# Kernel optimization log

Hardware: AMD Instinct MI355X
Metric: run time of the kernel (lower is better)

Reference implementation:

```python
import jax, jax.numpy as jnp
from jax import lax
import numpy as np

D_MODEL = 1024
BATCH = 8
SEQ = 2048
DEPTH = 2
DEC_BATCH = 128
DEC_SEQ = 8

N_META = 16
N_MIXERS = 2
N_GDN_LAYERS = (DEPTH + 1) // 2
N_RWKV_LAYERS = DEPTH // 2
GDN_QK_HEADS = 8
GDN_V_HEADS = 16
GDN_HEAD_K = 128
GDN_HEAD_V = 128
GDN_KEY_DIM = GDN_QK_HEADS * GDN_HEAD_K
GDN_VALUE_DIM = GDN_V_HEADS * GDN_HEAD_V
GDN_CONV_DIM = 2 * GDN_KEY_DIM + GDN_VALUE_DIM
GDN_IN_DIM = GDN_CONV_DIM + GDN_VALUE_DIM + 2 * GDN_V_HEADS
CONV_W = 4
CHUNK = 64
RWKV_HEAD = 64
RWKV_HEADS = D_MODEL // RWKV_HEAD
DECAY_LORA = 64
A_LORA = 64
RMS_EPS = 1e-6
GN_EPS = 64e-5


def rmsnorm(x, w):
    xf = x.astype(jnp.float32)
    return xf * lax.rsqrt(jnp.mean(xf * xf, -1, keepdims=True) + RMS_EPS) * w.astype(jnp.float32)


def l2norm(x, eps=1e-6):
    return x * lax.rsqrt(jnp.sum(x * x, -1, keepdims=True) + eps)


def causal_conv(u, buf, w):
    T = u.shape[1]
    up = jnp.concatenate([buf.astype(u.dtype), u], 1)
    y = up[:, 0:T] * w[:, 0]
    for j in range(1, CONV_W):
        y = y + up[:, j:j + T] * w[:, j]
    return jax.nn.silu(y), up[:, up.shape[1] - (CONV_W - 1):]


def gdn_chunked(q, k, v, g, beta, S0, chunk):
    B, T, H, DK = q.shape
    DV = v.shape[-1]
    n = T // chunk

    def blocks(t):
        t = t.reshape((B, n, chunk) + t.shape[2:])
        return t.transpose((1, 0, 3, 2) + tuple(range(4, t.ndim)))

    q, k, v, g, beta = blocks(q), blocks(k), blocks(v), blocks(g), blocks(beta)
    gc = jnp.cumsum(g, axis=-1)
    causal = jnp.tril(jnp.ones((chunk, chunk), bool))
    strict = jnp.tril(jnp.ones((chunk, chunk), bool), -1)
    decay = jnp.exp(jnp.where(causal, gc[..., :, None] - gc[..., None, :], -jnp.inf))
    kb = k * beta[..., None]
    vb = v * beta[..., None]
    L = jnp.where(strict, jnp.einsum('nbhik,nbhjk->nbhij', kb, k) * decay, 0.0)
    A = L + jnp.eye(chunk, dtype=L.dtype)
    rhs = jnp.concatenate([vb, kb * jnp.exp(gc)[..., None]], -1)
    sol = lax.linalg.triangular_solve(A, rhs, left_side=True, lower=True, unit_diagonal=True)
    u, wk = sol[..., :DV], sol[..., DV:]
    attn = jnp.einsum('nbhik,nbhjk->nbhij', q, k) * decay
    g_last = gc[..., -1]
    k_dec = k * jnp.exp(g_last[..., None] - gc)[..., None]
    q_dec = q * jnp.exp(gc)[..., None]

    def step(S, inp):
        u_c, w_c, a_c, qd_c, kd_c, gl_c = inp
        v_new = u_c - jnp.einsum('bhck,bhkv->bhcv', w_c, S)
        o = jnp.einsum('bhck,bhkv->bhcv', qd_c, S) + jnp.einsum('bhij,bhjv->bhiv', a_c, v_new)
        S = S * jnp.exp(gl_c)[..., None, None] + jnp.einsum('bhck,bhcv->bhkv', kd_c, v_new)
        return S, o

    S, o = lax.scan(step, S0.astype(jnp.float32), (u, wk, attn, q_dec, k_dec, g_last))
    return o.transpose(1, 0, 3, 2, 4).reshape(B, T, H, DV), S


def gdn_mixer(xn, S0, conv_buf, w_in, conv_w, a_log, dt_bias, gn_w, w_out, segments):
    B, T, _ = xn.shape
    proj = xn @ w_in
    c1 = GDN_CONV_DIM
    c2 = c1 + GDN_VALUE_DIM
    c3 = c2 + GDN_V_HEADS
    qkv, z, b, a = proj[..., :c1], proj[..., c1:c2], proj[..., c2:c3], proj[..., c3:]
    qkv, new_buf = causal_conv(qkv, conv_buf, conv_w)
    rep = GDN_V_HEADS // GDN_QK_HEADS
    q = jnp.repeat(l2norm(qkv[..., :GDN_KEY_DIM].reshape(B, T, GDN_QK_HEADS, GDN_HEAD_K)), rep, axis=2) * (GDN_HEAD_K ** -0.5)
    k = jnp.repeat(l2norm(qkv[..., GDN_KEY_DIM:2 * GDN_KEY_DIM].reshape(B, T, GDN_QK_HEADS, GDN_HEAD_K)), rep, axis=2)
    v = qkv[..., 2 * GDN_KEY_DIM:].reshape(B, T, GDN_V_HEADS, GDN_HEAD_V)
    beta = jax.nn.sigmoid(b)
    g = -jnp.exp(a_log.astype(jnp.float32)) * jax.nn.softplus(a + dt_bias)
    S = S0
    outs = []
    start = 0
    for length, chunk in segments:
        o_seg, S = gdn_chunked(q[:, start:start + length], k[:, start:start + length], v[:, start:start + length],
                               g[:, start:start + length], beta[:, start:start + length], S, chunk)
        outs.append(o_seg)
        start += length
    o = jnp.concatenate(outs, 1)
    o = rmsnorm(o, gn_w) * jax.nn.silu(z.reshape(B, T, GDN_V_HEADS, GDN_HEAD_V))
    return o.reshape(B, T, GDN_VALUE_DIM) @ w_out, S, new_buf


def rwkv_mixer(xn, S0, shift_prev, mu, w_rkvz, w0, w1, w2, a0, a1, a2, k_k, k_a, r_k, lnx_w, lnx_b, w_o):
    B, T, D = xn.shape
    H, N = RWKV_HEADS, RWKV_HEAD
    xprev = jnp.concatenate([shift_prev[:, None].astype(jnp.float32), xn[:, :-1]], 1)
    xx = xprev - xn
    xs = xn[None] + xx[None] * mu[:, None, None, :]
    rkvz = jnp.einsum('sbtd,sde->sbte', xs[:4], w_rkvz)
    r, k, v, z = rkvz[0], rkvz[1], rkvz[2], rkvz[3]
    w = -jax.nn.softplus(-(w0 + jnp.tanh(xs[4] @ w1) @ w2)) - 0.5
    a = jax.nn.sigmoid(a0 + (xs[5] @ a1) @ a2)
    kk = l2norm((k * k_k).reshape(B, T, H, N))
    k = k * (1.0 + (a - 1.0) * k_a)
    decay = jnp.exp(-jnp.exp(w))
    hs = lambda t: t.reshape(B, T, H, N)
    r_h, k_h, v_h, a_h, d_h = hs(r), hs(k), hs(v), hs(a), hs(decay)
    b_h = kk * a_h
    tm = lambda t: t.transpose(1, 0, 2, 3)

    def step(S, inp):
        r_t, k_t, v_t, d_t, kk_t, b_t = inp
        S = (S * d_t[:, :, None, :]
             + jnp.einsum('bhvk,bhk->bhv', S, -kk_t)[..., None] * b_t[:, :, None, :]
             + v_t[..., None] * k_t[:, :, None, :])
        return S, jnp.einsum('bhvk,bhk->bhv', S, r_t)

    S, y = lax.scan(step, S0.astype(jnp.float32), (tm(r_h), tm(k_h), tm(v_h), tm(d_h), tm(kk), tm(b_h)))
    y = y.transpose(1, 0, 2, 3)
    mean = jnp.mean(y, -1, keepdims=True)
    var = jnp.mean(jnp.square(y - mean), -1, keepdims=True)
    y = (y - mean) * lax.rsqrt(var + GN_EPS) * lnx_w.reshape(H, N) + lnx_b.reshape(H, N)
    y = y + jnp.sum(r_h * k_h * r_k, -1, keepdims=True) * v_h
    y = y.reshape(B, T, D) * jax.nn.silu(z)
    return y @ w_o, S, xn[:, -1]


def trunk(x, gdn_S, gdn_conv, rwkv_S, rwkv_shift, norm_w, final_norm_w, gdn_p, rwkv_p, segments):
    new_gdn_S, new_gdn_conv, new_rwkv_S, new_rwkv_shift = [], [], [], []
    for i in range(DEPTH):
        xn = rmsnorm(x, norm_w[i])
        j = i // N_MIXERS
        if i % N_MIXERS == 0:
            out, S, buf = gdn_mixer(xn, gdn_S[j], gdn_conv[j], *[p[j] for p in gdn_p], segments)
            new_gdn_S.append(S)
            new_gdn_conv.append(buf)
        else:
            out, S, sh = rwkv_mixer(xn, rwkv_S[j], rwkv_shift[j], *[p[j] for p in rwkv_p])
            new_rwkv_S.append(S)
            new_rwkv_shift.append(sh)
        x = x + out.astype(x.dtype)
    y = rmsnorm(x, final_norm_w).astype(x.dtype)
    return y, jnp.stack(new_gdn_S), jnp.stack(new_gdn_conv), jnp.stack(new_rwkv_S), jnp.stack(new_rwkv_shift)


def setup_inputs(seed: int = 0) -> dict:
    key = jax.random.key(seed)
    ks = jax.random.split(key, 32)
    nrm = jax.random.normal
    uni = jax.random.uniform
    D = D_MODEL
    NA, NB = N_GDN_LAYERS, N_RWKV_LAYERS
    dt = jnp.exp(uni(ks[12], (NA, GDN_V_HEADS), minval=float(np.log(1e-3)), maxval=float(np.log(1e-1))))
    return {
        'x_prompt': nrm(ks[0], (BATCH, SEQ, D)),
        'x_sample': nrm(ks[1], (DEC_BATCH, DEC_SEQ, D)),
        'state_gdn': 0.05 * nrm(ks[2], (NA, DEC_BATCH, GDN_V_HEADS, GDN_HEAD_K, GDN_HEAD_V)),
        'state_gdn_conv': nrm(ks[3], (NA, DEC_BATCH, CONV_W - 1, GDN_CONV_DIM)),
        'state_rwkv': 0.1 * nrm(ks[4], (NB, DEC_BATCH, RWKV_HEADS, RWKV_HEAD, RWKV_HEAD)),
        'state_rwkv_shift': nrm(ks[5], (NB, DEC_BATCH, D)),
        'meta_tokens': nrm(ks[6], (N_META, D)),
        'norm_w': 1.0 + 0.01 * nrm(ks[7], (DEPTH, D)),
        'final_norm_w': 1.0 + 0.01 * nrm(ks[8], (D,)),
        'gdn_w_in': nrm(ks[9], (NA, D, GDN_IN_DIM)) * D ** -0.5,
        'gdn_conv_w': nrm(ks[10], (NA, GDN_CONV_DIM, CONV_W)) * CONV_W ** -0.5,
        'gdn_a_log': jnp.log(uni(ks[11], (NA, GDN_V_HEADS), minval=1.0, maxval=16.0)),
        'gdn_dt_bias': dt + jnp.log(-jnp.expm1(-dt)),
        'gdn_norm_w': 1.0 + 0.01 * nrm(ks[13], (NA, GDN_HEAD_V)),
        'gdn_w_out': nrm(ks[14], (NA, GDN_VALUE_DIM, D)) * GDN_VALUE_DIM ** -0.5,
        'rwkv_mu': uni(ks[15], (NB, 6, D)),
        'rwkv_w_rkvz': nrm(ks[16], (NB, 4, D, D)) * D ** -0.5,
        'rwkv_w0': uni(ks[17], (NB, D), minval=-6.0, maxval=-1.0),
        'rwkv_w1': 0.1 * nrm(ks[18], (NB, D, DECAY_LORA)) * D ** -0.5,
        'rwkv_w2': 0.1 * nrm(ks[19], (NB, DECAY_LORA, D)) * DECAY_LORA ** -0.5,
        'rwkv_a0': 0.1 * nrm(ks[20], (NB, D)),
        'rwkv_a1': nrm(ks[21], (NB, D, A_LORA)) * D ** -0.5,
        'rwkv_a2': 0.1 * nrm(ks[22], (NB, A_LORA, D)) * A_LORA ** -0.5,
        'rwkv_k_k': 0.85 + 0.05 * nrm(ks[23], (NB, D)),
        'rwkv_k_a': 1.0 + 0.05 * nrm(ks[24], (NB, D)),
        'rwkv_r_k': 0.1 * nrm(ks[25], (NB, RWKV_HEADS, RWKV_HEAD)),
        'rwkv_lnx_w': 1.0 + 0.01 * nrm(ks[26], (NB, D)),
        'rwkv_lnx_b': 0.01 * nrm(ks[27], (NB, D)),
        'rwkv_w_o': nrm(ks[28], (NB, D, D)) * D ** -0.5,
    }


def reference(x_prompt, x_sample, state_gdn, state_gdn_conv, state_rwkv, state_rwkv_shift,
              meta_tokens, norm_w, final_norm_w,
              gdn_w_in, gdn_conv_w, gdn_a_log, gdn_dt_bias, gdn_norm_w, gdn_w_out,
              rwkv_mu, rwkv_w_rkvz, rwkv_w0, rwkv_w1, rwkv_w2, rwkv_a0, rwkv_a1, rwkv_a2,
              rwkv_k_k, rwkv_k_a, rwkv_r_k, rwkv_lnx_w, rwkv_lnx_b, rwkv_w_o):
    gdn_p = (gdn_w_in, gdn_conv_w, gdn_a_log, gdn_dt_bias, gdn_norm_w, gdn_w_out)
    rwkv_p = (rwkv_mu, rwkv_w_rkvz, rwkv_w0, rwkv_w1, rwkv_w2, rwkv_a0, rwkv_a1, rwkv_a2,
              rwkv_k_k, rwkv_k_a, rwkv_r_k, rwkv_lnx_w, rwkv_lnx_b, rwkv_w_o)
    f32 = jnp.float32
    Bp, Tp, _ = x_prompt.shape
    meta = jnp.broadcast_to(meta_tokens.astype(x_prompt.dtype)[None], (Bp, N_META, D_MODEL))
    xp = jnp.concatenate([meta, x_prompt], 1)
    z_gdn = jnp.zeros((N_GDN_LAYERS, Bp, GDN_V_HEADS, GDN_HEAD_K, GDN_HEAD_V), f32)
    z_conv = jnp.zeros((N_GDN_LAYERS, Bp, CONV_W - 1, GDN_CONV_DIM), f32)
    z_rwkv = jnp.zeros((N_RWKV_LAYERS, Bp, RWKV_HEADS, RWKV_HEAD, RWKV_HEAD), f32)
    z_shift = jnp.zeros((N_RWKV_LAYERS, Bp, D_MODEL), f32)
    y_p, p_gdn, p_gdn_conv, p_rwkv, p_rwkv_shift = trunk(
# ... rest of the reference not shown
```

## Files before the change

kernel.hip:

```cpp
#include <hip/hip_runtime.h>
#include <hip/hip_cooperative_groups.h>
#include <cstdio>
#include <cstring>
namespace cg = cooperative_groups;

#ifndef MK_COOP
#define MK_COOP 1
#endif

typedef _Float16 h16;
typedef _Float16 h16x8 __attribute__((ext_vector_type(8)));
typedef _Float16 h16x4 __attribute__((ext_vector_type(4)));
typedef _Float16 h16x2 __attribute__((ext_vector_type(2)));
typedef float f32x4 __attribute__((ext_vector_type(4)));
typedef float f32x2 __attribute__((ext_vector_type(2)));

namespace pg8 {
#define PG8_LAS __attribute__((address_space(3)))
constexpr int BM = 256, BK = 64, HALF = 128, HTB = HALF * BK * 2, STAGE_BYTES = 8 * HTB, NXCD = 8, WGM = 8;
__host__ __device__ __forceinline__ int lds_byte(int r, int c) { const int st = (r >> 4) * 2 + (c >> 5), rr = r & 15, cc = c & 31, ob = rr * 64 + cc * 2; return st * 1024 + (ob ^ (((ob >> 9) & 1) << 5)); }
__host__ __device__ __forceinline__ void stage_rc(int b, int& R, int& C) { const int st = b / 1024, sb = b % 1024, swz = sb ^ (((sb >> 9) & 1) << 5); R = (st >> 1) * 16 + swz / 64; C = (st & 1) * 32 + (swz % 64) / 2; }
__host__ __device__ __forceinline__ int perm32(int rho) { const int n = rho >> 4, i = rho & 15; return 8 * (i >> 2) + 4 * n + (i & 3); }
struct Unit { int pm, pn; };
struct Gemm { const h16* A; const h16* Bt; int M, N, K; };
// ... 143 lines not shown
constexpr size_t WS_END = WS_BAR + 16384;
constexpr int NCH = 33, NITEM = 128 * NCH;
constexpr size_t O_YP = 0, O_YS = 16777216, O_PG = 17825792, O_PGC = 19922944, O_PR = 20021248, O_PRS = 20545536, O_SG = 20553728, O_SGC = 54108160, O_SR = 55681024, O_SRS = 64069632;

struct TJob { const float* src; h16* dst; int srcK, srcN, dst_ld, row0, nrows, col0, ncols, tile0; };
struct Args {
    const float* in[29];
    float* out; unsigned char* ws;
    int ph_lo, ph_hi;
};
constexpr int NTILES_PREP = 3648;
enum { I_XP = 0, I_XS, I_SG, I_SGC, I_SR, I_SRS, I_META, I_NW, I_FNW, I_WIN, I_CW, I_ALOG, I_DTB, I_GNW, I_WOUT, I_MU, I_WRKVZ, I_W0, I_W1, I_W2, I_A0, I_A1, I_A2, I_KK, I_KA, I_RK, I_LNW, I_LNB, I_WO };

__device__ __forceinline__ float wave_sum(float v) {
#pragma unroll
    for (int o = 32; o > 0; o >>= 1) v += __shfl_xor(v, o);
    return v;
}
#define DPP_ADD(x, ctrl) ((x) + __builtin_bit_cast(float, __builtin_amdgcn_update_dpp(0, __builtin_bit_cast(int, (x)), (ctrl), 0xF, 0xF, true)))
__device__ __forceinline__ float red8(float x) { x = DPP_ADD(x, 0xB1); x = DPP_ADD(x, 0x4E); x = DPP_ADD(x, 0x141); return x; }
__device__ __forceinline__ float red16(float x) { x = DPP_ADD(x, 0xB1); x = DPP_ADD(x, 0x4E); x = DPP_ADD(x, 0x141); x = DPP_ADD(x, 0x140); return x; }
__device__ __forceinline__ float wsum(float x) { x = red16(x); x += __shfl_xor(x, 16); x += __shfl_xor(x, 32); return x; }
__device__ __forceinline__ float sq4(const f32x4 v) { return v[0] * v[0] + v[1] * v[1] + v[2] * v[2] + v[3] * v[3]; }
__device__ __forceinline__ float sigmoidf_(float x) { return 1.0f / (1.0f + expf(-x)); }
__device__ __forceinline__ float siluf_(float x) { return x / (1.0f + expf(-x)); }
__device__ __forceinline__ float softplusf_(float x) { return x > 20.0f ? x : log1pf(expf(x)); }
__device__ __forceinline__ void row_bt(int r, int& b, int& t, bool& samp) {
    if (r < NPR) { b = r / TP; t = r - b * TP; samp = false; } else { const int q = r - NPR; b = q >> 3; t = q & 7; samp = true; }
}
__device__ __forceinline__ const float* xrow(const Args& a, int r) {
    if (r < NPR) { const int b = r / TP, t = r - b * TP; return t < 16 ? a.in[I_META] + (size_t)t * DM : a.in[I_XP] + ((size_t)b * 2048 + (t - 16)) * DM; }
    return a.in[I_XS] + (size_t)(r - NPR) * DM;
}
__device__ __forceinline__ h16x8 pack8(const f32x4 v0, const f32x4 v1) {
    h16x8 w; w[0] = (h16)v0[0]; w[1] = (h16)v0[1]; w[2] = (h16)v0[2]; w[3] = (h16)v0[3]; w[4] = (h16)v1[0]; w[5] = (h16)v1[1]; w[6] = (h16)v1[2]; w[7] = (h16)v1[3]; return w;
}


#define XB_TMO      128
#define XB_XCNT(j)  (256  + 64 * (j))
#define XB_XSUB(j)  (1280 + 64 * (j))
#define XB_XGEN(j)  (2304 + 64 * (j))
#define XB_TOP      3328
#define XB_TOPGEN   3392
#define XCD_BAR_WORDS 3456
#define XB_SPIN_CAP (1u << 20)
__device__ __forceinline__ unsigned xb_ld(unsigned* p)              { return __hip_atomic_load(p, __ATOMIC_RELAXED, __HIP_MEMORY_SCOPE_AGENT); }
__device__ __forceinline__ unsigned xb_add(unsigned* p, unsigned v) { return __hip_atomic_fetch_add(p, v, __ATOMIC_RELAXED, __HIP_MEMORY_SCOPE_AGENT); }
__device__ __forceinline__ unsigned xb_xcc_id() { return (unsigned)__builtin_amdgcn_s_getreg((3 << 11) | 20) & 0xFu; }
// ... 270 lines not shown
    const int stt = tid >> 6, sp = tid & 63;
    for (int it = 256 + blockIdx.x; it < 256 + 4096; it += gridDim.x) {
        const bool samp = it >= 256; const int q = samp ? it - 256 : it;
        const int seq = q >> 1, vhalf = q & 1, b = seq >> 4, hv = seq & 15, hq = hv >> 1;
        const int T = samp ? 8 : TP, row0 = samp ? NPR + b * 8 : b * TP;
        const int v = vhalf * 64 + vl;
        float S[16];
        if (samp) { const float* spp = a.in[I_SG] + ((size_t)(b * 16 + hv) * 128 + kq * 16) * 128 + v;
#pragma unroll
            for (int i = 0; i < 16; ++i) S[i] = spp[(size_t)i * 128]; }
        else {
#pragma unroll
            for (int i = 0; i < 16; ++i) S[i] = 0.f; }
        h16x4 pqk; h16 pv; float pg = 0.f, pb = 0.f;
        { const h16* rp = qkv + (size_t)(row0 + stt) * 4096;
          pqk = *(const h16x4*)(rp + (sp < 32 ? hq * 128 + sp * 4 : 1024 + hq * 128 + (sp - 32) * 4)); pv = rp[2048 + hv * 128 + vhalf * 64 + sp];
          if (tid < 8) { pb = gb[(size_t)(row0 + tid) * 32 + hv]; pg = gb[(size_t)(row0 + tid) * 32 + 16 + hv]; } }
        __syncthreads();
        int cur = 0;
        for (int t0 = 0; t0 < T; t0 += 8) {
            float* Lb = ldsf + cur * 2576;
            *(f32x4*)(Lb + (sp < 32 ? 0 : 1024) + stt * 128 + (sp & 31) * 4) = (f32x4){(float)pqk[0], (float)pqk[1], (float)pqk[2], (float)pqk[3]};
            Lb[2048 + stt * 64 + sp] = (float)pv;
            if (tid < 8) { Lb[2560 + tid] = expf(pg); Lb[2568 + tid] = pb; }
            __syncthreads();
            if (t0 + 8 < T) { const h16* rp = qkv + (size_t)(row0 + t0 + 8 + stt) * 4096;
                pqk = *(const h16x4*)(rp + (sp < 32 ? hq * 128 + sp * 4 : 1024 + hq * 128 + (sp - 32) * 4)); pv = rp[2048 + hv * 128 + vhalf * 64 + sp];
                if (tid < 8) { pb = gb[(size_t)(row0 + t0 + 8 + tid) * 32 + hv]; pg = gb[(size_t)(row0 + t0 + 8 + tid) * 32 + 16 + hv]; } }
#pragma unroll 2
            for (int tt = 0; tt < 8; ++tt) {
                const float al = Lb[2560 + tt], be = Lb[2568 + tt], vv = Lb[2048 + tt * 64 + vl];
                const f32x4* kp = (const f32x4*)(Lb + 1024 + tt * 128 + kq * 16); const f32x4* qp = (const f32x4*)(Lb + tt * 128 + kq * 16);
                float kr[16];
                float dot = 0.f;
#pragma unroll
                for (int i = 0; i < 4; ++i) { const f32x4 kv = kp[i]; kr[4 * i] = kv[0]; kr[4 * i + 1] = kv[1]; kr[4 * i + 2] = kv[2]; kr[4 * i + 3] = kv[3]; }
#pragma unroll
                for (int i = 0; i < 16; ++i) dot += kr[i] * S[i];
                dot = red8(dot);
                const float c = be * (vv - al * dot);
                float od = 0.f;
#pragma unroll
                for (int i = 0; i < 4; ++i) { const f32x4 qv = qp[i];
#pragma unroll
                    for (int j = 0; j < 4; ++j) { const float s = al * S[4 * i + j] + kr[4 * i + j] * c; S[4 * i + j] = s; od += qv[j] * s; } }
                od = red8(od);
                if (kq == 0) obuf[(size_t)(row0 + t0 + tt) * 2048 + hv * 128 + v] = (h16)od;
// ... 35 lines not shown
#pragma unroll
            for (int j4 = 0; j4 < 16; ++j4) { const f32x4 g4 = *(const f32x4*)(gs + 4 * j4);
#pragma unroll
                for (int jj = 0; jj < 4; ++jj) sgc += (4 * j4 + jj <= ht) ? g4[jj] : 0.f; }
            gcs[ht] = sgc; if (valid) GC[(size_t)itm * 64 + ht] = sgc; }
        __syncthreads();
        if (valid) {
            float gci[4], bei[4];
#pragma unroll
            for (int r = 0; r < 4; ++r) { gci[r] = gcs[16 * ib + 4 * lq + r]; bei[r] = bs[16 * ib + 4 * lq + r]; }
#pragma unroll
            for (int jb = 0; jb < 4; ++jb) {
                h16* aqp = AQ + (size_t)itm * 4096 + (size_t)(16 * ib + 4 * lq) * 64 + 16 * jb + lr;
                if (jb > ib) {
#pragma unroll
                    for (int r = 0; r < 4; ++r) aqp[r * 64] = (h16)0.f;
                } else {
                    f32x4 ckk = (f32x4){0.f, 0.f, 0.f, 0.f}, cqk = (f32x4){0.f, 0.f, 0.f, 0.f};
#pragma unroll
                    for (int ks = 0; ks < 4; ++ks) {
                        ckk = __builtin_amdgcn_mfma_f32_16x16x32_f16(ak[ks], kf[jb][ks], ckk, 0, 0, 0); cqk = __builtin_amdgcn_mfma_f32_16x16x32_f16(aq[ks], kf[jb][ks], cqk, 0, 0, 0); }
                    const int j = 16 * jb + lr; const float gcj = gcs[j];
#pragma unroll
                    for (int r = 0; r < 4; ++r) { const int i = 16 * ib + 4 * lq + r; const float dec = expf(gci[r] - gcj);
                        Am[i * 64 + j] = (j < i) ? bei[r] * ckk[r] * dec : 0.f;
                        aqp[r * 64] = (h16)((j <= i) ? cqk[r] * dec : 0.f); }
                }
            }
        }
        __syncthreads();
        if (valid) {
            float x[64];
            if (ht < 128) {
#pragma unroll
                for (int i = 0; i < 64; ++i) x[i] = (float)xr[i >> 1][i & 1] * bs[i]; }
            else {
#pragma unroll
                for (int i = 0; i < 64; ++i) x[i] = (float)xr[i >> 1][i & 1] * bs[i] * expf(gcs[i]); }
            {
                f32x4 ab0[8], ab1[8];
#define SUB_LOAD(dst, i, c) do { _Pragma("unroll") for (int v_ = 0; v_ < 8; ++v_) if (32 * (c) + 4 * v_ < (i)) dst[v_] = *(const f32x4*)(Am + (i) * 64 + 32 * (c) + 4 * v_); } while (0)
#define SUB_FMA(src, i, c) do { _Pragma("unroll") for (int v_ = 0; v_ < 8; ++v_) { const int j_ = 32 * (c) + 4 * v_; \
                    if (j_ < (i))     a0 = __builtin_fmaf(src[v_][0], x[j_], a0); if (j_ + 1 < (i)) a1 = __builtin_fmaf(src[v_][1], x[j_ + 1], a1); \
                    if (j_ + 2 < (i)) a2 = __builtin_fmaf(src[v_][2], x[j_ + 2], a2); if (j_ + 3 < (i)) a3 = __builtin_fmaf(src[v_][3], x[j_ + 3], a3); } } while (0)
                SUB_LOAD(ab0, 1, 0);
#pragma unroll
                for (int i = 1; i < 33; i += 2) {
                    { float a0 = 0.f, a1 = 0.f, a2 = 0.f, a3 = 0.f; SUB_LOAD(ab1, i + 1, 0); __builtin_amdgcn_sched_barrier(0); SUB_FMA(ab0, i, 0); x[i] -= (a0 + a1) + (a2 + a3); }
                    { float a0 = 0.f, a1 = 0.f, a2 = 0.f, a3 = 0.f; SUB_LOAD(ab0, i + 2, 0); __builtin_amdgcn_sched_barrier(0); SUB_FMA(ab1, i + 1, 0); x[i + 1] -= (a0 + a1) + (a2 + a3); }
                }
#pragma unroll
                for (int i = 33; i < 64; ++i) {
                    float a0 = 0.f, a1 = 0.f, a2 = 0.f, a3 = 0.f;
                    SUB_LOAD(ab1, i, 1); __builtin_amdgcn_sched_barrier(0); SUB_FMA(ab0, i, 0);
                    if (i + 1 < 64) SUB_LOAD(ab0, i + 1, 0);
                    __builtin_amdgcn_sched_barrier(0); SUB_FMA(ab1, i, 1);
                    x[i] -= (a0 + a1) + (a2 + a3);
                }
#undef SUB_LOAD
#undef SUB_FMA
            }
// ... 30 lines not shown
        h16x8 wf[4], qf[4], af[2], ks0, ks1; h16x4 ut[2]; f32x4 gcr; float gl;
        const int si = tid >> 3, skg = tid & 7;
#define GDN_LOAD(c) do { const int itm_ = seq * NCH + (c); const int rowb_ = b * TP + 64 * (c); \
            _Pragma("unroll") for (int ks = 0; ks < 4; ++ks) { wf[ks] = *(const h16x8*)(WW + (size_t)itm_ * 8192 + (size_t)(16 * ib + lr) * 128 + 32 * ks + 8 * lq); \
                qf[ks] = *(const h16x8*)(qkv + (size_t)(rowb_ + 16 * ib + lr) * 4096 + hq * 128 + 32 * ks + 8 * lq); } \
            _Pragma("unroll") for (int k2 = 0; k2 < 2; ++k2) af[k2] = *(const h16x8*)(AQ + (size_t)itm_ * 4096 + (size_t)(16 * ib + lr) * 64 + 32 * k2 + 8 * lq); \
            _Pragma("unroll") for (int vt = 0; vt < 2; ++vt) ut[vt] = *(const h16x4*)(UT + (size_t)itm_ * 8192 + (size_t)(v0 + 16 * (2 * vp + vt) + lr) * 64 + 16 * ib + 4 * lq); \
            gcr = *(const f32x4*)(GC + (size_t)itm_ * 64 + 16 * ib + 4 * lq); gl = GC[(size_t)itm_ * 64 + 63]; \
            { const h16* kp_ = qkv + (size_t)(rowb_ + si) * 4096 + 1024 + hq * 128 + 16 * skg; ks0 = *(const h16x8*)kp_; ks1 = *(const h16x8*)(kp_ + 8); } } while (0)
        GDN_LOAD(0);
        for (int c = 0; c < NCH; ++c) {
            const int rowb = b * TP + 64 * c, nval = (TP - 64 * c) < 64 ? (TP - 64 * c) : 64;
            __syncthreads();
#pragma unroll
            for (int jj = 0; jj < 8; ++jj) { kT[(16 * skg + jj) * 72 + si] = ks0[jj]; kT[(16 * skg + 8 + jj) * 72 + si] = ks1[jj]; }
            f32x4 c1[2], c2[2];
#pragma unroll
            for (int vt = 0; vt < 2; ++vt) { c1[vt] = (f32x4){0.f, 0.f, 0.f, 0.f}; c2[vt] = (f32x4){0.f, 0.f, 0.f, 0.f}; }
#pragma unroll
            for (int vt = 0; vt < 2; ++vt)
#pragma unroll
                for (int ks = 0; ks < 4; ++ks) { const h16x8 bf = *(const h16x8*)(ST + (16 * (2 * vp + vt) + lr) * 136 + 32 * ks + 8 * lq);
                    c1[vt] = __builtin_amdgcn_mfma_f32_16x16x32_f16(wf[ks], bf, c1[vt], 0, 0, 0); c2[vt] = __builtin_amdgcn_mfma_f32_16x16x32_f16(qf[ks], bf, c2[vt], 0, 0, 0); }
            const float egl = expf(gl);
            f32x4 eg, es;
#pragma unroll
            for (int r = 0; r < 4; ++r) { eg[r] = expf(gcr[r]); es[r] = expf(gl - gcr[r]); }
#pragma unroll
            for (int vt = 0; vt < 2; ++vt) { h16x4 vn, vs;
#pragma unroll
                for (int r = 0; r < 4; ++r) { const float x = (float)ut[vt][r] - c1[vt][r]; vn[r] = (h16)x; vs[r] = (h16)(x * es[r]); }
                *(h16x4*)(vnT + (16 * (2 * vp + vt) + lr) * 72 + 16 * ib + 4 * lq) = vn; *(h16x4*)(vsT + (16 * (2 * vp + vt) + lr) * 72 + 16 * ib + 4 * lq) = vs; }
            const h16x8 afc0 = af[0], afc1 = af[1];
            __syncthreads();
            if (c + 1 < NCH) GDN_LOAD(c + 1);
#pragma unroll
            for (int vt = 0; vt < 2; ++vt) {
                f32x4 c3 = (f32x4){0.f, 0.f, 0.f, 0.f};
                c3 = __builtin_amdgcn_mfma_f32_16x16x32_f16(afc0, *(const h16x8*)(vnT + (16 * (2 * vp + vt) + lr) * 72 + 8 * lq), c3, 0, 0, 0);
                c3 = __builtin_amdgcn_mfma_f32_16x16x32_f16(afc1, *(const h16x8*)(vnT + (16 * (2 * vp + vt) + lr) * 72 + 32 + 8 * lq), c3, 0, 0, 0);
#pragma unroll
                for (int r = 0; r < 4; ++r) { const int i = 16 * ib + 4 * lq + r;
                    if (i < nval) obuf[(size_t)(rowb + i) * 2048 + hv * 128 + v0 + 16 * (2 * vp + vt) + lr] = (h16)(eg[r] * c2[vt][r] + c3[r]); }
            }
            const h16x8 ka0 = *(const h16x8*)(kT + (16 * wid + lr) * 72 + 8 * lq), ka1 = *(const h16x8*)(kT + (16 * wid + lr) * 72 + 32 + 8 * lq);
#pragma unroll
            for (int vt = 0; vt < 4; ++vt) {
                Sacc[vt] = Sacc[vt] * egl;
                Sacc[vt] = __builtin_amdgcn_mfma_f32_16x16x32_f16(ka0, *(const h16x8*)(vsT + (16 * vt + lr) * 72 + 8 * lq), Sacc[vt], 0, 0, 0);
                Sacc[vt] = __builtin_amdgcn_mfma_f32_16x16x32_f16(ka1, *(const h16x8*)(vsT + (16 * vt + lr) * 72 + 32 + 8 * lq), Sacc[vt], 0, 0, 0);
// ... 78 lines not shown
    }
}

__device__ __forceinline__ void phase_rwkv_prep(const Args& a) {
    const int lane = threadIdx.x & 63, wid = threadIdx.x >> 6;
    h16* rkvz = (h16*)(a.ws + WS_RKVZ); const h16* lo = (const h16*)(a.ws + WS_LOUT);
    float* dbuf = (float*)(a.ws + WS_DB); h16* kkb = (h16*)(a.ws + WS_KKB); h16* bbb = (h16*)(a.ws + WS_BBB); float* rkb = (float*)(a.ws + WS_RK); h16* k2b = (h16*)(a.ws + WS_K2);
    float pw0[2][8], pa0[2][8], pkk[2][8], pka[2][8], prk[2][8];
#pragma unroll
    for (int j = 0; j < 2; ++j)
#pragma unroll
        for (int i = 0; i < 8; ++i) { const int c = j * 512 + lane * 8 + i; pw0[j][i] = a.in[I_W0][c]; pa0[j][i] = a.in[I_A0][c]; pkk[j][i] = a.in[I_KK][c]; pka[j][i] = a.in[I_KA][c]; prk[j][i] = a.in[I_RK][c]; }
    for (int row = blockIdx.x * 8 + wid; row < NR; row += gridDim.x * 8) {
        h16x8 r[2], k[2], wl[2], al[2];
#pragma unroll
        for (int j = 0; j < 2; ++j) { const size_t e = (size_t)row * 1024 + j * 512 + lane * 8; const size_t e2 = (size_t)row * 2048 + j * 512 + lane * 8;
            r[j] = *(const h16x8*)(rkvz + e); k[j] = *(const h16x8*)(rkvz + (size_t)MP * 1024 + e); wl[j] = *(const h16x8*)(lo + e2); al[j] = *(const h16x8*)(lo + e2 + 1024); }
#pragma unroll
        for (int j = 0; j < 2; ++j) {
            float kkv[8], aa[8], dd[8]; h16x8 k2o; float ss = 0.f, rk = 0.f;
#pragma unroll
            for (int i = 0; i < 8; ++i) {
                const float w = -softplusf_(-(pw0[j][i] + (float)wl[j][i])) - 0.5f;
                dd[i] = expf(-expf(w));
                aa[i] = sigmoidf_(pa0[j][i] + (float)al[j][i]);
                const float kf = (float)k[j][i];
                kkv[i] = kf * pkk[j][i]; ss += kkv[i] * kkv[i];
                const float k2 = kf * (1.0f + (aa[i] - 1.0f) * pka[j][i]);
                rk += (float)r[j][i] * k2 * prk[j][i];
                k2o[i] = (h16)k2;
            }
            ss = red8(ss); rk = red8(rk);
            const float inv = rsqrtf(ss + 1e-6f);
            h16x8 kko, bbo;
#pragma unroll
            for (int i = 0; i < 8; ++i) { const float kk = kkv[i] * inv; kko[i] = (h16)kk; bbo[i] = (h16)(kk * aa[i]); }
            const size_t e = (size_t)row * 1024 + j * 512 + lane * 8;
            *(h16x8*)(k2b + e) = k2o; *(h16x8*)(kkb + e) = kko; *(h16x8*)(bbb + e) = bbo;
            *(f32x4*)(dbuf + e) = (f32x4){dd[0], dd[1], dd[2], dd[3]}; *(f32x4*)(dbuf + e + 4) = (f32x4){dd[4], dd[5], dd[6], dd[7]};
            if ((lane & 7) == 0) rkb[(size_t)row * 16 + j * 8 + (lane >> 3)] = rk;
        }
    }
}

__device__ __forceinline__ void phase_rwkv_scan(const Args& a, float* ldsf) {
    const int tid = threadIdx.x, lane = tid & 63, wid = tid >> 6;
    const bool prod = wid >= 4;
    const int rl = lane >> 3, kq = lane & 7;
    const int st = tid & 255, stt = st >> 4, sc4 = (st & 15) * 4;
    const h16* rkvz = (const h16*)(a.ws + WS_RKVZ); const float* dbuf = (const float*)(a.ws + WS_DB); const h16* k2b = (const h16*)(a.ws + WS_K2);
    const h16* kkb = (const h16*)(a.ws + WS_KKB); const h16* bbb = (const h16*)(a.ws + WS_BBB);
    float* ybuf = (float*)(a.ws + WS_YBUF);
    for (int it = blockIdx.x; it < 256 + 4096; it += gridDim.x) {
        const bool samp = it >= 256; const int q = samp ? it - 256 : it;
        const int seq = q >> 1, half = q & 1, b = seq >> 4, h = seq & 15;
        const int T = samp ? 8 : TP, row0 = samp ? NPR + b * 8 : b * TP;
        const int v = half * 32 + (wid & 3) * 8 + rl;
        f32x2 S[4];
        if (!prod && samp) { const float* sp = a.in[I_SR] + ((size_t)(b * 16 + h) * 64 + v) * 64 + kq * 8; const f32x4 s0 = *(const f32x4*)sp, s1 = *(const f32x4*)(sp + 4);
            S[0] = (f32x2){s0[0], s0[1]}; S[1] = (f32x2){s0[2], s0[3]}; S[2] = (f32x2){s1[0], s1[1]}; S[3] = (f32x2){s1[2], s1[3]}; }
        else {
#pragma unroll
            for (int i = 0; i < 4; ++i) S[i] = (f32x2){0.f, 0.f}; }
        h16x4 pr = {}, pk = {}, pv = {}, pkk = {}, pb = {}; f32x4 pd = {0.f, 0.f, 0.f, 0.f};
        if (prod && stt < T) { const size_t e = (size_t)(row0 + stt) * 1024 + h * 64 + sc4;
            pr = *(const h16x4*)(rkvz + e); pk = *(const h16x4*)(k2b + e); pv = *(const h16x4*)(rkvz + (size_t)2 * MP * 1024 + e); pd = *(const f32x4*)(dbuf + e); pkk = *(const h16x4*)(kkb + e); pb = *(const h16x4*)(bbb + e); }
        __syncthreads();
        int cur = 0;
        for (int t0 = 0; t0 < T; t0 += 16) {
            float* Lb = ldsf + cur * 6144;
            if (prod) {
                float* p = Lb + stt * 64 + sc4;
                *(f32x4*)p = (f32x4){(float)pr[0], (float)pr[1], (float)pr[2], (float)pr[3]};
                *(f32x4*)(p + 1024) = (f32x4){(float)pk[0], (float)pk[1], (float)pk[2], (float)pk[3]};
                *(f32x4*)(p + 2048) = pd;
                *(f32x4*)(p + 3072) = (f32x4){(float)pkk[0], (float)pkk[1], (float)pkk[2], (float)pkk[3]};
                *(f32x4*)(p + 4096) = (f32x4){(float)pb[0], (float)pb[1], (float)pb[2], (float)pb[3]};
                *(f32x4*)(p + 5120) = (f32x4){(float)pv[0], (float)pv[1], (float)pv[2], (float)pv[3]};
            }
            __syncthreads();
            if (prod) {
                if (t0 + 16 + stt < T) { const size_t e = (size_t)(row0 + t0 + 16 + stt) * 1024 + h * 64 + sc4;
                    pr = *(const h16x4*)(rkvz + e); pk = *(const h16x4*)(k2b + e); pv = *(const h16x4*)(rkvz + (size_t)2 * MP * 1024 + e); pd = *(const f32x4*)(dbuf + e); pkk = *(const h16x4*)(kkb + e); pb = *(const h16x4*)(bbb + e); }
            } else {
                for (int hh = 0; hh < 2; ++hh) {
                    if (t0 + hh * 8 >= T) break;
                    float yv[8];
                    f32x4 Rr0[2], Rr1[2], Rk0[2], Rk1[2], Rd0[2], Rd1[2], Rq0[2], Rq1[2], Rb0[2], Rb1[2]; float Rv[2];
#define RW_LOAD(slot, idx) do { const float* p_ = Lb + (idx) * 64 + kq * 8; \
                        Rq0[slot] = *(const f32x4*)(p_ + 3072); Rq1[slot] = *(const f32x4*)(p_ + 3076); Rd0[slot] = *(const f32x4*)(p_ + 2048); Rd1[slot] = *(const f32x4*)(p_ + 2052); \
                        Rb0[slot] = *(const f32x4*)(p_ + 4096); Rb1[slot] = *(const f32x4*)(p_ + 4100); Rk0[slot] = *(const f32x4*)(p_ + 1024); Rk1[slot] = *(const f32x4*)(p_ + 1028); \
                        Rr0[slot] = *(const f32x4*)p_; Rr1[slot] = *(const f32x4*)(p_ + 4); Rv[slot] = Lb[5120 + (idx) * 64 + v]; } while (0)
                    RW_LOAD(0, hh * 8);
#pragma unroll
                    for (int t8 = 0; t8 < 8; ++t8) {
                        const int sl = t8 & 1;
                        if (t8 < 7) RW_LOAD(sl ^ 1, hh * 8 + t8 + 1);
                        __builtin_amdgcn_sched_barrier(0);
                        const f32x4 r0 = Rr0[sl], r1 = Rr1[sl], k0 = Rk0[sl], k1 = Rk1[sl], d0 = Rd0[sl], d1 = Rd1[sl], q0 = Rq0[sl], q1 = Rq1[sl], b0 = Rb0[sl], b1 = Rb1[sl];
                        const float vv = Rv[sl];
                        f32x2 sa2 = S[0] * (f32x2){q0[0], q0[1]} + S[1] * (f32x2){q0[2], q0[3]};
                        f32x2 sb2 = S[2] * (f32x2){q1[0], q1[1]} + S[3] * (f32x2){q1[2], q1[3]};
                        sa2 = sa2 + sb2;
                        const float nsa = -red8(sa2[0] + sa2[1]);
                        S[0] = S[0] * (f32x2){d0[0], d0[1]} + nsa * (f32x2){b0[0], b0[1]} + vv * (f32x2){k0[0], k0[1]};
                        S[1] = S[1] * (f32x2){d0[2], d0[3]} + nsa * (f32x2){b0[2], b0[3]} + vv * (f32x2){k0[2], k0[3]};
                        S[2] = S[2] * (f32x2){d1[0], d1[1]} + nsa * (f32x2){b1[0], b1[1]} + vv * (f32x2){k1[0], k1[1]};
                        S[3] = S[3] * (f32x2){d1[2], d1[3]} + nsa * (f32x2){b1[2], b1[3]} + vv * (f32x2){k1[2], k1[3]};
                        f32x2 ya = S[0] * (f32x2){r0[0], r0[1]} + S[1] * (f32x2){r0[2], r0[3]};
                        f32x2 yb = S[2] * (f32x2){r1[0], r1[1]} + S[3] * (f32x2){r1[2], r1[3]};
                        ya = ya + yb;
                        yv[t8] = red8(ya[0] + ya[1]);
                    }
#undef RW_LOAD
                    float ysel = yv[0];
#pragma unroll
                    for (int t8 = 1; t8 < 8; ++t8) ysel = (kq == t8) ? yv[t8] : ysel;
                    ybuf[(size_t)(row0 + t0 + hh * 8 + kq) * 1024 + h * 64 + v] = ysel;
                }
            }
            cur ^= 1;
        }
        if (!prod) { float* so = a.out + (samp ? O_SR : O_PR) + ((size_t)(b * 16 + h) * 64 + v) * 64 + kq * 8;
            *(f32x4*)so = (f32x4){S[0][0], S[0][1], S[1][0], S[1][1]}; *(f32x4*)(so + 4) = (f32x4){S[2][0], S[2][1], S[3][0], S[3][1]}; }
    }
}

__device__ __forceinline__ void phase_rwkv_gate(const Args& a) {
    const int lane = threadIdx.x & 63, wid = threadIdx.x >> 6;
    const float* ybuf = (const float*)(a.ws + WS_YBUF); const float* rkb = (const float*)(a.ws + WS_RK);
    const h16* rkvz = (const h16*)(a.ws + WS_RKVZ); h16* yg = (h16*)(a.ws + WS_YG);
    float lw[2][8], lb[2][8];
#pragma unroll
    for (int j = 0; j < 2; ++j)
#pragma unroll
        for (int i = 0; i < 8; ++i) { const int c = j * 512 + lane * 8 + i; lw[j][i] = a.in[I_LNW][c]; lb[j][i] = a.in[I_LNB][c]; }
    for (int row = blockIdx.x * 8 + wid; row < NR; row += gridDim.x * 8) {
        f32x4 y0[2], y1[2]; h16x8 vv[2], zz[2]; float rk[2];
#pragma unroll
        for (int j = 0; j < 2; ++j) { const size_t e = (size_t)row * 1024 + j * 512 + lane * 8;
            y0[j] = *(const f32x4*)(ybuf + e); y1[j] = *(const f32x4*)(ybuf + e + 4); vv[j] = *(const h16x8*)(rkvz + (size_t)2 * MP * 1024 + e); zz[j] = *(const h16x8*)(rkvz + (size_t)3 * MP * 1024 + e);
            rk[j] = rkb[(size_t)row * 16 + j * 8 + (lane >> 3)]; }
#pragma unroll
        for (int j = 0; j < 2; ++j) {
            float y[8] = {y0[j][0], y0[j][1], y0[j][2], y0[j][3], y1[j][0], y1[j][1], y1[j][2], y1[j][3]};
            float sm = 0.f;
#pragma unroll
            for (int i = 0; i < 8; ++i) sm += y[i];
// ... 112 lines not shown
```

Before: 2.170 ms.

## Restructure RWKV scan to two value rows per lane with deeper staging; fast exp

The RWKV-7 wkv scan now gives each 16-lane group two value rows, each lane holding 4 key columns of state for both. Each lane loads one f32x4 per operand per token instead of two and reuses it across both rows. The producer waves now stage 32 tokens per LDS buffer with two register stages in flight, which cuts the number of block barriers per sequence. The output reductions are deferred and batched after the 8-token loop. Separately, expf, sigmoid, silu and softplus are replaced with hardware exp2/rcp/log intrinsics, trading a little accuracy for fewer instructions.

```diff
diff --git a/kernel.hip b/kernel.hip
--- a/kernel.hip
+++ b/kernel.hip
@@ -189,9 +189,10 @@
 __device__ __forceinline__ float red16(float x) { x = DPP_ADD(x, 0xB1); x = DPP_ADD(x, 0x4E); x = DPP_ADD(x, 0x141); x = DPP_ADD(x, 0x140); return x; }
 __device__ __forceinline__ float wsum(float x) { x = red16(x); x += __shfl_xor(x, 16); x += __shfl_xor(x, 32); return x; }
 __device__ __forceinline__ float sq4(const f32x4 v) { return v[0] * v[0] + v[1] * v[1] + v[2] * v[2] + v[3] * v[3]; }
-__device__ __forceinline__ float sigmoidf_(float x) { return 1.0f / (1.0f + expf(-x)); }
-__device__ __forceinline__ float siluf_(float x) { return x / (1.0f + expf(-x)); }
-__device__ __forceinline__ float softplusf_(float x) { return x > 20.0f ? x : log1pf(expf(x)); }
+__device__ __forceinline__ float fexp_(float x) { return __builtin_amdgcn_exp2f(x * 1.4426950408889634f); }
+__device__ __forceinline__ float sigmoidf_(float x) { return __builtin_amdgcn_rcpf(1.0f + fexp_(-x)); }
+__device__ __forceinline__ float siluf_(float x) { return x * __builtin_amdgcn_rcpf(1.0f + fexp_(-x)); }
+__device__ __forceinline__ float softplusf_(float x) { if (x > 20.0f) return x; const float t = fexp_(x); return t < 0.02f ? t * (1.0f - t * (0.5f - t * 0.33333334f)) : __builtin_amdgcn_logf(1.0f + t) * 0.6931471805599453f; }
 __device__ __forceinline__ void row_bt(int r, int& b, int& t, bool& samp) {
     if (r < NPR) { b = r / TP; t = r - b * TP; samp = false; } else { const int q = r - NPR; b = q >> 3; t = q & 7; samp = true; }
 }
@@ -508,7 +509,7 @@
             float* Lb = ldsf + cur * 2576;
             *(f32x4*)(Lb + (sp < 32 ? 0 : 1024) + stt * 128 + (sp & 31) * 4) = (f32x4){(float)pqk[0], (float)pqk[1], (float)pqk[2], (float)pqk[3]};
             Lb[2048 + stt * 64 + sp] = (float)pv;
-            if (tid < 8) { Lb[2560 + tid] = expf(pg); Lb[2568 + tid] = pb; }
+            if (tid < 8) { Lb[2560 + tid] = fexp_(pg); Lb[2568 + tid] = pb; }
             __syncthreads();
             if (t0 + 8 < T) { const h16* rp = qkv + (size_t)(row0 + t0 + 8 + stt) * 4096;
                 pqk = *(const h16x4*)(rp + (sp < 32 ? hq * 128 + sp * 4 : 1024 + hq * 128 + (sp - 32) * 4)); pv = rp[2048 + hv * 128 + vhalf * 64 + sp];
@@ -590,7 +591,7 @@
                         ckk = __builtin_amdgcn_mfma_f32_16x16x32_f16(ak[ks], kf[jb][ks], ckk, 0, 0, 0); cqk = __builtin_amdgcn_mfma_f32_16x16x32_f16(aq[ks], kf[jb][ks], cqk, 0, 0, 0); }
                     const int j = 16 * jb + lr; const float gcj = gcs[j];
 #pragma unroll
-                    for (int r = 0; r < 4; ++r) { const int i = 16 * ib + 4 * lq + r; const float dec = expf(gci[r] - gcj);
+                    for (int r = 0; r < 4; ++r) { const int i = 16 * ib + 4 * lq + r; const float dec = fexp_(gci[r] - gcj);
                         Am[i * 64 + j] = (j < i) ? bei[r] * ckk[r] * dec : 0.f;
                         aqp[r * 64] = (h16)((j <= i) ? cqk[r] * dec : 0.f); }
                 }
@@ -604,7 +605,7 @@
                 for (int i = 0; i < 64; ++i) x[i] = (float)xr[i >> 1][i & 1] * bs[i]; }
             else {
 #pragma unroll
-                for (int i = 0; i < 64; ++i) x[i] = (float)xr[i >> 1][i & 1] * bs[i] * expf(gcs[i]); }
+                for (int i = 0; i < 64; ++i) x[i] = (float)xr[i >> 1][i & 1] * bs[i] * fexp_(gcs[i]); }
             {
                 f32x4 ab0[8], ab1[8];
 #define SUB_LOAD(dst, i, c) do { _Pragma("unroll") for (int v_ = 0; v_ < 8; ++v_) if (32 * (c) + 4 * v_ < (i)) dst[v_] = *(const f32x4*)(Am + (i) * 64 + 32 * (c) + 4 * v_); } while (0)
@@ -681,10 +682,10 @@
 #pragma unroll
                 for (int ks = 0; ks < 4; ++ks) { const h16x8 bf = *(const h16x8*)(ST + (16 * (2 * vp + vt) + lr) * 136 + 32 * ks + 8 * lq);
                     c1[vt] = __builtin_amdgcn_mfma_f32_16x16x32_f16(wf[ks], bf, c1[vt], 0, 0, 0); c2[vt] = __builtin_amdgcn_mfma_f32_16x16x32_f16(qf[ks], bf, c2[vt], 0, 0, 0); }
-            const float egl = expf(gl);
+            const float egl = fexp_(gl);
             f32x4 eg, es;
 #pragma unroll
-            for (int r = 0; r < 4; ++r) { eg[r] = expf(gcr[r]); es[r] = expf(gl - gcr[r]); }
+            for (int r = 0; r < 4; ++r) { eg[r] = fexp_(gcr[r]); es[r] = fexp_(gl - gcr[r]); }
 #pragma unroll
             for (int vt = 0; vt < 2; ++vt) { h16x4 vn, vs;
 #pragma unroll
@@ -809,7 +810,7 @@
 #pragma unroll
             for (int i = 0; i < 8; ++i) {
                 const float w = -softplusf_(-(pw0[j][i] + (float)wl[j][i])) - 0.5f;
-                dd[i] = expf(-expf(w));
+                dd[i] = fexp_(-fexp_(w));
                 aa[i] = sigmoidf_(pa0[j][i] + (float)al[j][i]);
                 const float kf = (float)k[j][i];
                 kkv[i] = kf * pkk[j][i]; ss += kkv[i] * kkv[i];
@@ -830,87 +831,82 @@
     }
 }
 
+struct RwStage { h16x4 r[2], k[2], v[2], kk[2], b[2]; f32x4 d[2]; };
 __device__ __forceinline__ void phase_rwkv_scan(const Args& a, float* ldsf) {
     const int tid = threadIdx.x, lane = tid & 63, wid = tid >> 6;
     const bool prod = wid >= 4;
-    const int rl = lane >> 3, kq = lane & 7;
+    const int g = lane >> 4, kq = lane & 15;
     const int st = tid & 255, stt = st >> 4, sc4 = (st & 15) * 4;
     const h16* rkvz = (const h16*)(a.ws + WS_RKVZ); const float* dbuf = (const float*)(a.ws + WS_DB); const h16* k2b = (const h16*)(a.ws + WS_K2);
     const h16* kkb = (const h16*)(a.ws + WS_KKB); const h16* bbb = (const h16*)(a.ws + WS_BBB);
     float* ybuf = (float*)(a.ws + WS_YBUF);
+#define RW_GLOAD(R, tbase) do { _Pragma("unroll") for (int u_ = 0; u_ < 2; ++u_) { const int tok_ = (tbase) + stt + 16 * u_; if (tok_ < T) { const size_t e_ = (size_t)(row0 + tok_) * 1024 + h * 64 + sc4; \
+        R.r[u_] = *(const h16x4*)(rkvz + e_); R.k[u_] = *(const h16x4*)(k2b + e_); R.v[u_] = *(const h16x4*)(rkvz + (size_t)2 * MP * 1024 + e_); R.d[u_] = *(const f32x4*)(dbuf + e_); \
+        R.kk[u_] = *(const h16x4*)(kkb + e_); R.b[u_] = *(const h16x4*)(bbb + e_); } } } while (0)
+#define RW_LWRITE(R, Lb) do { _Pragma("unroll") for (int u_ = 0; u_ < 2; ++u_) { float* p_ = (Lb) + (stt + 16 * u_) * 64 + sc4; \
+        *(f32x4*)p_ = (f32x4){(float)R.r[u_][0], (float)R.r[u_][1], (float)R.r[u_][2], (float)R.r[u_][3]}; \
+        *(f32x4*)(p_ + 2048) = (f32x4){(float)R.k[u_][0], (float)R.k[u_][1], (float)R.k[u_][2], (float)R.k[u_][3]}; \
+        *(f32x4*)(p_ + 4096) = R.d[u_]; \
+        *(f32x4*)(p_ + 6144) = (f32x4){(float)R.kk[u_][0], (float)R.kk[u_][1], (float)R.kk[u_][2], (float)R.kk[u_][3]}; \
+        *(f32x4*)(p_ + 8192) = (f32x4){(float)R.b[u_][0], (float)R.b[u_][1], (float)R.b[u_][2], (float)R.b[u_][3]}; \
+        *(f32x4*)(p_ + 10240) = (f32x4){(float)R.v[u_][0], (float)R.v[u_][1], (float)R.v[u_][2], (float)R.v[u_][3]}; } } while (0)
     for (int it = blockIdx.x; it < 256 + 4096; it += gridDim.x) {
         const bool samp = it >= 256; const int q = samp ? it - 256 : it;
         const int seq = q >> 1, half = q & 1, b = seq >> 4, h = seq & 15;
         const int T = samp ? 8 : TP, row0 = samp ? NPR + b * 8 : b * TP;
-        const int v = half * 32 + (wid & 3) * 8 + rl;
-        f32x2 S[4];
-        if (!prod && samp) { const float* sp = a.in[I_SR] + ((size_t)(b * 16 + h) * 64 + v) * 64 + kq * 8; const f32x4 s0 = *(const f32x4*)sp, s1 = *(const f32x4*)(sp + 4);
-            S[0] = (f32x2){s0[0], s0[1]}; S[1] = (f32x2){s0[2], s0[3]}; S[2] = (f32x2){s1[0], s1[1]}; S[3] = (f32x2){s1[2], s1[3]}; }
-        else {
-#pragma unroll
-            for (int i = 0; i < 4; ++i) S[i] = (f32x2){0.f, 0.f}; }
-        h16x4 pr = {}, pk = {}, pv = {}, pkk = {}, pb = {}; f32x4 pd = {0.f, 0.f, 0.f, 0.f};
-        if (prod && stt < T) { const size_t e = (size_t)(row0 + stt) * 1024 + h * 64 + sc4;
-            pr = *(const h16x4*)(rkvz + e); pk = *(const h16x4*)(k2b + e); pv = *(const h16x4*)(rkvz + (size_t)2 * MP * 1024 + e); pd = *(const f32x4*)(dbuf + e); pkk = *(const h16x4*)(kkb + e); pb = *(const h16x4*)(bbb + e); }
+        const int v0 = half * 32 + (wid & 3) * 8 + g * 2;
+        f32x4 S0 = {0.f, 0.f, 0.f, 0.f}, S1 = {0.f, 0.f, 0.f, 0.f};
+        if (!prod && samp) { const float* sp = a.in[I_SR] + ((size_t)(b * 16 + h) * 64 + v0) * 64 + kq * 4; S0 = *(const f32x4*)sp; S1 = *(const f32x4*)(sp + 64); }
+        RwStage RA = {}, RB = {};
+        if (prod) { RW_GLOAD(RA, 0); RW_GLOAD(RB, 32); }
         __syncthreads();
-        int cur = 0;
-        for (int t0 = 0; t0 < T; t0 += 16) {
-            float* Lb = ldsf + cur * 6144;
-            if (prod) {
-                float* p = Lb + stt * 64 + sc4;
-                *(f32x4*)p = (f32x4){(float)pr[0], (float)pr[1], (float)pr[2], (float)pr[3]};
-                *(f32x4*)(p + 1024) = (f32x4){(float)pk[0], (float)pk[1], (float)pk[2], (float)pk[3]};
-                *(f32x4*)(p + 2048) = pd;
-                *(f32x4*)(p + 3072) = (f32x4){(float)pkk[0], (float)pkk[1], (float)pkk[2], (float)pkk[3]};
-                *(f32x4*)(p + 4096) = (f32x4){(float)pb[0], (float)pb[1], (float)pb[2], (float)pb[3]};
-                *(f32x4*)(p + 5120) = (f32x4){(float)pv[0], (float)pv[1], (float)pv[2], (float)pv[3]};
-            }
-            __syncthreads();
-            if (prod) {
-                if (t0 + 16 + stt < T) { const size_t e = (size_t)(row0 + t0 + 16 + stt) * 1024 + h * 64 + sc4;
-                    pr = *(const h16x4*)(rkvz + e); pk = *(const h16x4*)(k2b + e); pv = *(const h16x4*)(rkvz + (size_t)2 * MP * 1024 + e); pd = *(const f32x4*)(dbuf + e); pkk = *(const h16x4*)(kkb + e); pb = *(const h16x4*)(bbb + e); }
-            } else {
-                for (int hh = 0; hh < 2; ++hh) {
-                    if (t0 + hh * 8 >= T) break;
-                    float yv[8];
-                    f32x4 Rr0[2], Rr1[2], Rk0[2], Rk1[2], Rd0[2], Rd1[2], Rq0[2], Rq1[2], Rb0[2], Rb1[2]; float Rv[2];
-#define RW_LOAD(slot, idx) do { const float* p_ = Lb + (idx) * 64 + kq * 8; \
-                        Rq0[slot] = *(const f32x4*)(p_ + 3072); Rq1[slot] = *(const f32x4*)(p_ + 3076); Rd0[slot] = *(const f32x4*)(p_ + 2048); Rd1[slot] = *(const f32x4*)(p_ + 2052); \
-                        Rb0[slot] = *(const f32x4*)(p_ + 4096); Rb1[slot] = *(const f32x4*)(p_ + 4100); Rk0[slot] = *(const f32x4*)(p_ + 1024); Rk1[slot] = *(const f32x4*)(p_ + 1028); \
-                        Rr0[slot] = *(const f32x4*)p_; Rr1[slot] = *(const f32x4*)(p_ + 4); Rv[slot] = Lb[5120 + (idx) * 64 + v]; } while (0)
-                    RW_LOAD(0, hh * 8);
-#pragma unroll
-                    for (int t8 = 0; t8 < 8; ++t8) {
-                        const int sl = t8 & 1;
-                        if (t8 < 7) RW_LOAD(sl ^ 1, hh * 8 + t8 + 1);
-                        __builtin_amdgcn_sched_barrier(0);
-                        const f32x4 r0 = Rr0[sl], r1 = Rr1[sl], k0 = Rk0[sl], k1 = Rk1[sl], d0 = Rd0[sl], d1 = Rd1[sl], q0 = Rq0[sl], q1 = Rq1[sl], b0 = Rb0[sl], b1 = Rb1[sl];
-                        const float vv = Rv[sl];
-                        f32x2 sa2 = S[0] * (f32x2){q0[0], q0[1]} + S[1] * (f32x2){q0[2], q0[3]};
-                        f32x2 sb2 = S[2] * (f32x2){q1[0], q1[1]} + S[3] * (f32x2){q1[2], q1[3]};
-                        sa2 = sa2 + sb2;
-                        const float nsa = -red8(sa2[0] + sa2[1]);
-                        S[0] = S[0] * (f32x2){d0[0], d0[1]} + nsa * (f32x2){b0[0], b0[1]} + vv * (f32x2){k0[0], k0[1]};
-                        S[1] = S[1] * (f32x2){d0[2], d0[3]} + nsa * (f32x2){b0[2], b0[3]} + vv * (f32x2){k0[2], k0[3]};
-                        S[2] = S[2] * (f32x2){d1[0], d1[1]} + nsa * (f32x2){b1[0], b1[1]} + vv * (f32x2){k1[0], k1[1]};
-                        S[3] = S[3] * (f32x2){d1[2], d1[3]} + nsa * (f32x2){b1[2], b1[3]} + vv * (f32x2){k1[2], k1[3]};
-                        f32x2 ya = S[0] * (f32x2){r0[0], r0[1]} + S[1] * (f32x2){r0[2], r0[3]};
-                        f32x2 yb = S[2] * (f32x2){r1[0], r1[1]} + S[3] * (f32x2){r1[2], r1[3]};
-                        ya = ya + yb;
-                        yv[t8] = red8(ya[0] + ya[1]);
+        for (int t0 = 0; t0 < T; t0 += 64) {
+#pragma unroll
+            for (int par = 0; par < 2; ++par) {
+                const int tb = t0 + 32 * par;
+                if (tb >= T) break;
+                float* Lb = ldsf + par * 12288;
+                if (prod) { if (par == 0) RW_LWRITE(RA, Lb); else RW_LWRITE(RB, Lb); }
+                __syncthreads();
+                if (prod) {
+                    if (par == 0) RW_GLOAD(RA, tb + 64); else RW_GLOAD(RB, tb + 64);
+                } else {
+                    for (int hh = 0; hh < 4; ++hh) {
+                        if (tb + hh * 8 >= T) break;
+                        float ya[8], yb[8];
+                        f32x4 Rr[2], Rk[2], Rd[2], Rq[2], Rb[2]; f32x2 Rv[2];
+#define RW_LOAD(slot, idx) do { const float* p_ = Lb + (idx) * 64 + kq * 4; \
+                            Rq[slot] = *(const f32x4*)(p_ + 6144); Rd[slot] = *(const f32x4*)(p_ + 4096); Rb[slot] = *(const f32x4*)(p_ + 8192); Rk[slot] = *(const f32x4*)(p_ + 2048); \
+                            Rr[slot] = *(const f32x4*)p_; Rv[slot] = *(const f32x2*)(Lb + 10240 + (idx) * 64 + v0); } while (0)
+                        RW_LOAD(0, hh * 8);
+#pragma unroll
+                        for (int t8 = 0; t8 < 8; ++t8) {
+                            const int sl = t8 & 1;
+                            if (t8 < 7) RW_LOAD(sl ^ 1, hh * 8 + t8 + 1);
+                            __builtin_amdgcn_sched_barrier(0);
+                            const f32x4 rr = Rr[sl], kk2 = Rk[sl], dd = Rd[sl], qq = Rq[sl], bb = Rb[sl]; const f32x2 vv = Rv[sl];
+                            const f32x4 m0 = S0 * qq, m1 = S1 * qq;
+                            const float nsa0 = -red16((m0[0] + m0[1]) + (m0[2] + m0[3])), nsa1 = -red16((m1[0] + m1[1]) + (m1[2] + m1[3]));
+                            S0 = S0 * dd + nsa0 * bb + vv[0] * kk2;
+                            S1 = S1 * dd + nsa1 * bb + vv[1] * kk2;
+                            const f32x4 n0 = S0 * rr, n1 = S1 * rr;
+                            ya[t8] = (n0[0] + n0[1]) + (n0[2] + n0[3]); yb[t8] = (n1[0] + n1[1]) + (n1[2] + n1[3]);
+                        }
+#undef RW_LOAD
+#pragma unroll
+                        for (int t8 = 0; t8 < 8; ++t8) { ya[t8] = red16(ya[t8]); yb[t8] = red16(yb[t8]); }
+                        f32x2 ysel = {ya[0], yb[0]};
+#pragma unroll
+                        for (int t8 = 1; t8 < 8; ++t8) { ysel[0] = (kq == t8) ? ya[t8] : ysel[0]; ysel[1] = (kq == t8) ? yb[t8] : ysel[1]; }
+                        if (kq < 8) *(f32x2*)(ybuf + (size_t)(row0 + tb + hh * 8 + kq) * 1024 + h * 64 + v0) = ysel;
                     }
-#undef RW_LOAD
-                    float ysel = yv[0];
-#pragma unroll
-                    for (int t8 = 1; t8 < 8; ++t8) ysel = (kq == t8) ? yv[t8] : ysel;
-                    ybuf[(size_t)(row0 + t0 + hh * 8 + kq) * 1024 + h * 64 + v] = ysel;
                 }
             }
-            cur ^= 1;
-        }
-        if (!prod) { float* so = a.out + (samp ? O_SR : O_PR) + ((size_t)(b * 16 + h) * 64 + v) * 64 + kq * 8;
-            *(f32x4*)so = (f32x4){S[0][0], S[0][1], S[1][0], S[1][1]}; *(f32x4*)(so + 4) = (f32x4){S[2][0], S[2][1], S[3][0], S[3][1]}; }
-    }
+        }
+        if (!prod) { float* so = a.out + (samp ? O_SR : O_PR) + ((size_t)(b * 16 + h) * 64 + v0) * 64 + kq * 4; *(f32x4*)so = S0; *(f32x4*)(so + 64) = S1; }
+    }
+#undef RW_GLOAD
+#undef RW_LWRITE
 }
 
 __device__ __forceinline__ void phase_rwkv_gate(const Args& a) {
```

Result: faster. 2.026 ms (-6.6%).
